# Performance work log

Measured on AMD Instinct MI355X. Metric: run time of the kernel, lower is better.

## Reference

```python
import math
import jax, jax.numpy as jnp
from jax import lax

D_MODEL = 1024
BATCH = 16
SEQ = 256
DEPTH = 2
DEC_BATCH = 8
DEC_SEQ = 4096
PAST_LEN = 512

GRID_W = 64
MIX_WIDTH = D_MODEL
GROUP_WIDTH = MIX_WIDTH // 4
MLA_HEADS = 4
MLA_NOPE = 64
MLA_ROPE = 32
MLA_V = 64
MLA_Q_RANK = 192
MLA_KV_RANK = 128
LRU_WIDTH = GROUP_WIDTH
LRU_BLOCKS = 4
LRU_CONV = 4
LRU_C = 8.0
POOL_WINDOWS = (2, 4, 8, 16)
POOL_CH = GROUP_WIDTH // len(POOL_WINDOWS)
DIFF_HEADS = 4
DIFF_DIM = GROUP_WIDTH // (2 * DIFF_HEADS)
FF_HIDDEN = -(-8 * D_MODEL // (3 * 256)) * 256
ROPE_BASE = 10000.0
Q_BLOCK = 128
EPS = 1e-6
MLA_IN = MLA_Q_RANK + MLA_KV_RANK + MLA_ROPE
LRU_IN = 2 * LRU_WIDTH
POOL_IN = GROUP_WIDTH
DIFF_QK = DIFF_HEADS * 2 * DIFF_DIM
DIFF_IN = 2 * DIFF_QK + DIFF_HEADS * 2 * DIFF_DIM
IN_COLS = MLA_IN + LRU_IN + POOL_IN + DIFF_IN


def _rms(x, g):
    xf = x.astype(jnp.float32)
    y = xf * lax.rsqrt(jnp.mean(xf * xf, axis=-1, keepdims=True) + EPS)
    return (y * g.astype(jnp.float32)).astype(x.dtype)


def _axial_rope(n, rot_dim):
    rows = n // GRID_W
    row = jnp.repeat(jnp.arange(rows), GRID_W).astype(jnp.float32)
    col = jnp.tile(jnp.arange(GRID_W), rows).astype(jnp.float32)
    quarter = rot_dim // 4
    inv = ROPE_BASE ** (-jnp.arange(quarter, dtype=jnp.float32) / quarter)
    ang = jnp.concatenate([row[:, None] * inv, col[:, None] * inv], axis=-1)
    return jnp.cos(ang), jnp.sin(ang)


def _rope(x, cs):
    cos, sin = cs
    half = x.shape[-1] // 2
    shape = (1, x.shape[1]) + (1,) * (x.ndim - 3) + (half,)
    c = cos.reshape(shape).astype(x.dtype)
    s = sin.reshape(shape).astype(x.dtype)
    x1, x2 = x[..., :half], x[..., half:]
    return jnp.concatenate([x1 * c - x2 * s, x1 * s + x2 * c], axis=-1)


def _blockwise(q, fn):
    B, N = q.shape[:2]
    blk = min(Q_BLOCK, N)
    nb = N // blk
    qb = jnp.moveaxis(q.reshape((B, nb, blk) + q.shape[2:]), 1, 0)
    out = lax.map(fn, qb)
    out = jnp.moveaxis(out, 0, 1)
    return out.reshape((B, N) + out.shape[3:])


def _softmax_attention(q, k, v, scale):
    def blk(qb):
        s = jnp.einsum('bqhe,bkhe->bhqk', qb, k).astype(jnp.float32) * scale
        p = jax.nn.softmax(s, axis=-1).astype(v.dtype)
        return jnp.einsum('bhqk,bkhf->bqhf', p, v)
    return _blockwise(q, blk)


def _mla(u, lp, rope_cs, ctx):
    B, N, _ = u.shape
    c_q = u[..., :MLA_Q_RANK]
    c_kv = u[..., MLA_Q_RANK:MLA_Q_RANK + MLA_KV_RANK]
    k_r = u[..., MLA_Q_RANK + MLA_KV_RANK:]
    q = (_rms(c_q, lp['mla_q_norm_g']) @ lp['mla_w_uq']).reshape(B, N, MLA_HEADS, MLA_NOPE + MLA_ROPE)
    q_nope, q_rope = q[..., :MLA_NOPE], q[..., MLA_NOPE:]
    kv_lat = _rms(c_kv, lp['mla_kv_norm_g'])
    if ctx is None:
        lat_all, kr_all = kv_lat, k_r
    else:
        q_rope = _rope(q_rope, rope_cs)
        lat_all = jnp.concatenate([ctx[0], kv_lat], axis=1)
        kr_all = jnp.concatenate([ctx[1], _rope(k_r, rope_cs)], axis=1)
    K = lat_all.shape[1]
    kv = (lat_all @ lp['mla_w_ukv']).reshape(B, K, MLA_HEADS, MLA_NOPE + MLA_V)
    k = jnp.concatenate([kv[..., :MLA_NOPE],
                         jnp.broadcast_to(kr_all[:, :, None, :], (B, K, MLA_HEADS, MLA_ROPE))], axis=-1)
    v = kv[..., MLA_NOPE:]
    qf = jnp.concatenate([q_nope, q_rope], axis=-1)
    o = _softmax_attention(qf, k, v, 1.0 / math.sqrt(MLA_NOPE + MLA_ROPE))
    return o.reshape(B, N, MLA_HEADS * MLA_V), (kv_lat, k_r)


def _conv_centred(x, w, b):
    N = x.shape[1]
    xp = jnp.pad(x, ((0, 0), (1, LRU_CONV - 2), (0, 0)))
    y = b
    for j in range(LRU_CONV):
        y = y + xp[:, j:j + N] * w[j]
    return y


def _lin_combine(e1, e2):
    a1, b1 = e1
    a2, b2 = e2
    return a1 * a2, a2 * b1 + b2


def _rglru(u, lp, h0):
    B, N, _ = u.shape
    xb, gb = u[..., :LRU_WIDTH], u[..., LRU_WIDTH:]
    xc = _conv_centred(xb, lp['lru_conv_w'], lp['lru_conv_b'])
    xg = xc.reshape(B, N, LRU_BLOCKS, LRU_WIDTH // LRU_BLOCKS)

    def gate(w, bias):
        z = jnp.einsum('bngc,zgce->zbnge', xg, w).reshape(2, B, N, LRU_WIDTH) + bias[:, None, None, :]
        return jax.nn.sigmoid(z.astype(jnp.float32))

    r = gate(lp['lru_w_r'], lp['lru_b_r'])
    i = gate(lp['lru_w_i'], lp['lru_b_i'])
    log_a = -LRU_C * r * jax.nn.softplus(-lp['lru_lambda'].astype(jnp.float32))[:, None, None, :]
    a = jnp.exp(log_a)
    bt = jnp.sqrt(1.0 - jnp.exp(2.0 * log_a)) * i * xc.astype(jnp.float32)[None]
    a = jnp.stack([a[0], jnp.flip(a[1], axis=1)])
    bt = jnp.stack([bt[0], jnp.flip(bt[1], axis=1)])
    if h0 is not None:
        bt = bt.at[:, :, 0].add(a[:, :, 0] * jnp.moveaxis(h0, 1, 0).astype(jnp.float32))
    _, h = lax.associative_scan(_lin_combine, (a, bt), axis=2)
    y = (h[0] + jnp.flip(h[1], axis=1)).astype(u.dtype) * jax.nn.gelu(gb)
    final = jnp.moveaxis(h[:, :, -1], 0, 1).astype(u.dtype) if h0 is None else None
    return y, final


def _pool(u, lp):
    B, N, _ = u.shape
    uf = u.astype(jnp.float32)
    cs = jnp.concatenate([jnp.zeros((B, 1, POOL_IN), jnp.float32), jnp.cumsum(uf, axis=1)], axis=1)
    t = jnp.arange(N)
    outs = []
    for g, w in enumerate(POOL_WINDOWS):
        lo = jnp.clip(t - w // 2, 0, N)
        hi = jnp.clip(t + w // 2, 0, N)
        seg = cs[:, :, g * POOL_CH:(g + 1) * POOL_CH]
        mean = (seg[:, hi] - seg[:, lo]) / (hi - lo).astype(jnp.float32)[None, :, None]
        outs.append(mean - uf[..., g * POOL_CH:(g + 1) * POOL_CH])
    d = jnp.stack(outs, axis=2).astype(u.dtype)
    y = jnp.einsum('bngc,gce->bnge', d, lp['pool_w']).reshape(B, N, POOL_IN)
    return y * lp['pool_scale']


def _diff(u, lp, layer_idx, rope_cs, ctx):
    B, N, _ = u.shape
    q = u[..., :DIFF_QK].reshape(B, N, DIFF_HEADS, 2, DIFF_DIM)
    k = u[..., DIFF_QK:2 * DIFF_QK].reshape(B, N, DIFF_HEADS, 2, DIFF_DIM)
    v = u[..., 2 * DIFF_QK:].reshape(B, N, DIFF_HEADS, 2 * DIFF_DIM)
    if ctx is None:
        k_all, v_all = k, v
    else:
        q = _rope(q, rope_cs)
        k_all = jnp.concatenate([ctx[0], _rope(k, rope_cs)], axis=1)
        v_all = jnp.concatenate([ctx[1], v], axis=1)
    lam_init = 0.8 - 0.6 * math.exp(-0.3 * layer_idx)
    lv = lp['diff_lambda'].astype(jnp.float32)
    lam = jnp.exp(jnp.sum(lv[0] * lv[1])) - jnp.exp(jnp.sum(lv[2] * lv[3])) + lam_init
    scale = 1.0 / math.sqrt(DIFF_DIM)

    def blk(qb):
        s = jnp.einsum('bqhce,bkhce->bhcqk', qb, k_all).astype(jnp.float32) * scale
        p = jax.nn.softmax(s, axis=-1)
        att = (p[:, :, 0] - lam * p[:, :, 1]).astype(v_all.dtype)
        return jnp.einsum('bhqk,bkhf->bqhf', att, v_all)

    o = _blockwise(q, blk)
    o = _rms(o, lp['diff_norm_g']) * (1.0 - lam_init)
    return o.reshape(B, N, DIFF_HEADS * 2 * DIFF_DIM), (k, v)


def _layer(x, cond, lp, layer_idx, rope_mla, rope_diff, ctx):
    mod = (jax.nn.silu(cond) @ lp['w_ada'] + lp['b_ada'])[:, None, :]
    sh1, sc1, g1, sh2, sc2, g2 = jnp.split(mod, 6, axis=-1)
    h = _rms(x, lp['norm1_g']) * (1.0 + sc1) + sh1
    u = h @ lp['w_in']
    o1 = MLA_IN
    o2 = o1 + LRU_IN
    o3 = o2 + POOL_IN
    y_mla, (ckv, kr) = _mla(u[..., :o1], lp, rope_mla, None if ctx is None else ctx[0:2])
    y_lru, st = _rglru(u[..., o1:o2], lp, None if ctx is None else ctx[4])
    y_pool = _pool(u[..., o2:o3], lp)
    y_diff, (dk, dv) = _diff(u[..., o3:], lp, layer_idx, rope_diff, None if ctx is None else ctx[2:4])
    mix = jnp.concatenate([y_mla, y_lru, y_pool, y_diff], axis=-1) @ lp['w_out']
    x = x + g1 * mix
    h = _rms(x, lp['norm2_g']) * (1.0 + sc2) + sh2
    gu = h @ lp['w_gu']
    x = x + g2 * ((jax.nn.silu(gu[..., :FF_HIDDEN]) * gu[..., FF_HIDDEN:]) @ lp['w_down'])
    return x, (ckv, kr, dk, dv, st)


def setup_inputs(seed: int = 0) -> dict:
    key = jax.random.key(seed)
    ks = list(jax.random.split(key, 40))

    def nrm(idx, shape, s=1.0):
        return jax.random.normal(ks[idx], shape, jnp.float32) * s

    a_c = jax.random.uniform(ks[30], (DEPTH, 2, LRU_WIDTH), jnp.float32, minval=0.9, maxval=0.999)
    a0 = a_c ** (1.0 / LRU_C)
    lru_lambda = jnp.log(a0) - jnp.log1p(-a0)
    return {
        'x_prompt': nrm(0, (BATCH, SEQ, D_MODEL)),
        'x_sample': nrm(1, (DEC_BATCH, DEC_SEQ, D_MODEL)),
        'cache_mla_ckv': nrm(2, (DEC_BATCH, DEPTH, PAST_LEN, MLA_KV_RANK)),
        'cache_mla_krope': nrm(3, (DEC_BATCH, DEPTH, PAST_LEN, MLA_ROPE)),
        'cache_diff_k': nrm(4, (DEC_BATCH, DEPTH, PAST_LEN, DIFF_HEADS, 2, DIFF_DIM)),
        'cache_diff_v': nrm(5, (DEC_BATCH, DEPTH, PAST_LEN, DIFF_HEADS, 2 * DIFF_DIM)),
        'state_lru': nrm(6, (DEC_BATCH, DEPTH, 2, LRU_WIDTH), 0.5),
        'c': nrm(7, (DEC_BATCH, D_MODEL)),
        'c_ctx': nrm(8, (D_MODEL,)),
        'w_ada': nrm(9, (DEPTH, D_MODEL, 6 * D_MODEL), 0.5 * D_MODEL ** -0.5),
        'b_ada': nrm(10, (DEPTH, 6 * D_MODEL), 0.01),
        'norm1_g': 1.0 + nrm(11, (DEPTH, D_MODEL), 0.01),
        'norm2_g': 1.0 + nrm(12, (DEPTH, D_MODEL), 0.01),
        'w_in': nrm(13, (DEPTH, D_MODEL, IN_COLS), D_MODEL ** -0.5),
        'mla_q_norm_g': 1.0 + nrm(14, (DEPTH, MLA_Q_RANK), 0.01),
        'mla_w_uq': nrm(15, (DEPTH, MLA_Q_RANK, MLA_HEADS * (MLA_NOPE + MLA_ROPE)), MLA_Q_RANK ** -0.5),
        'mla_kv_norm_g': 1.0 + nrm(16, (DEPTH, MLA_KV_RANK), 0.01),
# ... rest of the reference not shown
```

## Files before the change

### kernel.hip

```cpp
#include <hip/hip_runtime.h>
#include <hip/hip_cooperative_groups.h>
#include <cstdio>
namespace cg = cooperative_groups;

#define DI __device__ __forceinline__
typedef unsigned short bf16_t;
typedef short bf16x8 __attribute__((ext_vector_type(8)));
typedef short s16x4 __attribute__((ext_vector_type(4)));
typedef float f32x4 __attribute__((ext_vector_type(4)));
typedef float f32x16 __attribute__((ext_vector_type(16)));
typedef unsigned u32x4 __attribute__((ext_vector_type(4)));
typedef unsigned u32x2 __attribute__((ext_vector_type(2)));
typedef __bf16 bf2_t __attribute__((ext_vector_type(2)));

constexpr int T = 36864, TCTX = 4096, TK = 40960, DM = 1024, NU = 2048, FF = 2816;
constexpr int NTILE = 576;
constexpr float EPS = 1e-6f;
constexpr int LDS_BYTES = 131072;

constexpr size_t OFF_WIN = 0;
constexpr size_t OFF_WOUT = OFF_WIN + (size_t)2 * 2048 * 1024 * 2;
constexpr size_t OFF_WGU = OFF_WOUT + (size_t)2 * 1024 * 1024 * 2;
constexpr size_t OFF_WD = OFF_WGU + (size_t)2 * 5632 * 1024 * 2;
constexpr size_t OFF_WUQ = OFF_WD + (size_t)2 * 1024 * 2816 * 2;
// ... 501 lines not shown
            if (!is_lat && ch >= 8) {
                float* o = p->out + OUT_DK + ((size_t)(b * 2 + l) * 256 + n0 + t) * 256 + (ch - 8) * 32;
#pragma unroll
                for (int i = 0; i < 8; ++i) *(f32x4*)(o + i * 4) = (f32x4){x[i * 4], x[i * 4 + 1], x[i * 4 + 2], x[i * 4 + 3]};
            }
            if (is_lat) {
                const int n = n0 + t;
#pragma unroll
                for (int i = 0; i < 4; ++i) {
                    const f32x4 c = *(const f32x4*)(RC + n * 16 + i * 4), s = *(const f32x4*)(RS + n * 16 + i * 4);
#pragma unroll
                    for (int j = 0; j < 4; ++j) { const float x1 = x[i * 4 + j], x2 = x[16 + i * 4 + j]; x[i * 4 + j] = x1 * c[j] - x2 * s[j]; x[16 + i * 4 + j] = x1 * s[j] + x2 * c[j]; }
                }
            }
            const float sc = (ch < 8) ? 0.17677669529663687f * 1.4426950408889634f : 1.0f;
            bf16_t* dst = (ch < 8) ? Qd + (size_t)(row0 + t) * 256 + ch * 32 : Kd + ((size_t)(ch - 8) * TK + krow0 + t) * 32;
#pragma unroll
            for (int i = 0; i < 4; ++i) {
                u32x4 o; o.x = pk_bf16(x[i * 8] * sc, x[i * 8 + 1] * sc); o.y = pk_bf16(x[i * 8 + 2] * sc, x[i * 8 + 3] * sc); o.z = pk_bf16(x[i * 8 + 4] * sc, x[i * 8 + 5] * sc); o.w = pk_bf16(x[i * 8 + 6] * sc, x[i * 8 + 7] * sc);
                *(u32x4*)(dst + i * 8) = o;
            }
        }
#pragma unroll
        for (int it = 0; it < 4; ++it) {
            const int id = tid + 512 * it; const int t = id >> 5, cc = id & 31;
            const u32x4 v = *(const u32x4*)(U + (size_t)(row0 + t) * NU + 1632 + cc * 8);
            *(u32x4*)(Vs + t * 264 + cc * 8) = v;
            if (!is_lat) {
                float* o = p->out + OUT_DV + ((size_t)(b * 2 + l) * 256 + n0 + t) * 256 + cc * 8;
                *(f32x4*)o = (f32x4){bflo(v.x), bfhi(v.x), bflo(v.y), bfhi(v.y)}; *(f32x4*)(o + 4) = (f32x4){bflo(v.z), bfhi(v.z), bflo(v.w), bfhi(v.w)};
            }
        }
    } else {
        const int j0 = (idx & 7) * 64;
        {
            const int t = tid >> 3, hc = tid & 7;
            const float* src = p->in[4] + (((size_t)b * 2 + l) * 512 + j0 + t) * 256 + hc * 32;
            bf16_t* dst = Kd + ((size_t)hc * TK + krow0 + t) * 32;
#pragma unroll
            for (int i = 0; i < 4; ++i) {
                const f32x4 a = *(const f32x4*)(src + i * 8), c = *(const f32x4*)(src + i * 8 + 4);
                u32x4 o; o.x = pk_bf16(a.x, a.y); o.y = pk_bf16(a.z, a.w); o.z = pk_bf16(c.x, c.y); o.w = pk_bf16(c.z, c.w);
                *(u32x4*)(dst + i * 8) = o;
            }
        }
#pragma unroll
        for (int it = 0; it < 8; ++it) {
            const int id = tid + 512 * it; const int t = id >> 6, c4 = id & 63;
            const f32x4 a = *(const f32x4*)(p->in[5] + (((size_t)b * 2 + l) * 512 + j0 + t) * 256 + c4 * 4);
            *(u32x2*)(Vs + t * 264 + c4 * 4) = pk4(a);
        }
    }
    __syncthreads();
    {
        const int c = tid & 255, th = tid >> 8;
        const bf16_t* vs = Vs + c + (th * 32) * 264;
        unsigned w[16];
#pragma unroll
        for (int j = 0; j < 16; ++j) w[j] = (unsigned)vs[(2 * j) * 264] | ((unsigned)vs[(2 * j + 1) * 264] << 16);
        bf16_t* dst = Vdt + ((size_t)(c >> 6) * 64 + (c & 63)) * TK + krow0 + th * 32;
#pragma unroll
        for (int i = 0; i < 2; ++i) {
            *(u32x4*)(dst + i * 16) = (u32x4){w[i * 8], w[i * 8 + 1], w[i * 8 + 4], w[i * 8 + 5]};
            *(u32x4*)(dst + i * 16 + 8) = (u32x4){w[i * 8 + 2], w[i * 8 + 3], w[i * 8 + 6], w[i * 8 + 7]};
        }
    }
}

DI void prep_pool(PP p, int l, int tt, unsigned char* sm) {
    asm volatile("" : "+s"(p));
    unsigned char* ws = p->ws;
    bf16_t* Ps = (bf16_t*)sm;
    bf16_t* Dd = (bf16_t*)(sm + 40960);
    const bf16_t* U = (const bf16_t*)(ws + OFF_U);
    bf16_t* MIX = (bf16_t*)(ws + OFF_H);
    const int tid = ltid(), lane = tid & 63, wave = tid >> 6, fr = lane & 15, fq = lane >> 4;
    const TileInfo ti = tile_info(tt);
    __syncthreads();
#pragma unroll
    for (int it = 0; it < 5; ++it) {
        const int id = tid + 512 * it; const int j = id >> 5, cc = id & 31; const int pos = ti.n0 - 8 + j;
        u32x4 v = {0u, 0u, 0u, 0u};
        if (pos >= 0 && pos < ti.seqlen) v = *(const u32x4*)(U + (size_t)(ti.row0 - 8 + j) * NU + 864 + cc * 8);
        *(u32x4*)(Ps + j * 256 + cc * 8) = v;
    }
    __syncthreads();
    {
        const int c = tid & 255, th = tid >> 8, g = c >> 6, half = 1 << g;
        float s = 0.f;
        for (int j = -half; j < half; ++j) s += bf2f(Ps[(th * 32 + 8 + j) * 256 + c]);
        for (int q = 0; q < 32; ++q) {
            const int t = th * 32 + q, pos = ti.n0 + t;
            const int lo = max(pos - half, 0), hi = min(pos + half, ti.seqlen);
            const float self = bf2f(Ps[(t + 8) * 256 + c]);
            const float d = s / (float)(hi - lo) - self;
            Dd[t * 264 + c] = (bf16_t)(pk_bf16(d, d) & 0xffffu);
            s += bf2f(Ps[(t + 8 + half) * 256 + c]) - bf2f(Ps[(t + 8 - half) * 256 + c]);
        }
    }
    __syncthreads();
    {
        const int g = wave >> 1, ntb = (wave & 1) * 2;
        f32x4 acc[4][2] = {};
        const bf16_t* Wp = (const bf16_t*)(ws + OFF_WPOOL) + (size_t)(l * 4 + g) * 4096;
#pragma unroll
        for (int ks = 0; ks < 2; ++ks) {
            bf16x8 bfr[2];
#pragma unroll
            for (int nt = 0; nt < 2; ++nt) bfr[nt] = *(const bf16x8*)(Wp + ((ntb + nt) * 16 + fr) * 64 + ks * 32 + fq * 8);
#pragma unroll
            for (int m = 0; m < 4; ++m) {
                const bf16x8 a = *(const bf16x8*)(Dd + (m * 16 + fr) * 264 + g * 64 + ks * 32 + fq * 8);
#pragma unroll
                for (int nt = 0; nt < 2; ++nt) acc[m][nt] = MFMA16(bfr[nt], a, acc[m][nt]);
            }
        }
#pragma unroll
        for (int nt = 0; nt < 2; ++nt) {
            const int e = (ntb + nt) * 16 + 4 * fq; const f32x4 sc = *(const f32x4*)(p->in[26] + l * 256 + g * 64 + e);
#pragma unroll
            for (int m = 0; m < 4; ++m) *(u32x2*)(MIX + (size_t)(ti.row0 + m * 16 + fr) * 1024 + 512 + g * 64 + e) = pk4(acc[m][nt] * sc);
        }
    }
}

DI void lru_item(PP p, int l, int tt, int g, int pass, unsigned char* sm) {
    asm volatile("" : "+s"(p));
    unsigned char* ws = p->ws;
    float* Xb = (float*)sm;
    float* Xc = (float*)(sm + 17408);
    bf16_t* Xcb = (bf16_t*)(sm + 33792);
    float* As = (float*)(sm + 43008);
    float* Bs = (float*)(sm + 75776);
    const bf16_t* U = (const bf16_t*)(ws + OFF_U);
    bf16_t* MIX = (bf16_t*)(ws + OFF_H);
    float* AGGA = (float*)(ws + OFF_AGG); float* AGGB = AGGA + (size_t)2 * NTILE * 256;
    const int tid = ltid(), lane = tid & 63, wave = tid >> 6, fr = lane & 15, fq = lane >> 4;
    const TileInfo ti = tile_info(tt);
    __syncthreads();
    float hcar = 0.f;
    if (pass == 2) {
        float* AG = (float*)(sm + 43008);
        const int nf = tt - ti.seq_first, nb = ti.seq_nt - 1 - nf;
        for (int id = tid; id < (ti.seq_nt - 1) * 128; id += 512) {
            const int slot = id >> 7, ab = (id >> 6) & 1, e = id & 63;
            int z, tile; if (slot < nf) { z = 0; tile = ti.seq_first + slot; } else { z = 1; tile = ti.seq_first + ti.seq_nt - 1 - (slot - nf); }
            AG[id] = (ab ? AGGB : AGGA)[((size_t)z * NTILE + tile) * 256 + g * 64 + e];
        }
        __syncthreads();
        if (tid < 128) {
            const int z = tid >> 6, e = tid & 63;
            float h = ti.is_lat ? p->in[6][(size_t)((ti.b * 2 + l) * 2 + z) * 256 + g * 64 + e] : 0.f;
            const int start = z ? nf : 0, cnt = z ? nb : nf;
            for (int s_ = start; s_ < start + cnt; ++s_) h = AG[s_ * 128 + e] * h + AG[s_ * 128 + 64 + e];
            hcar = h;
        }
    }
    for (int id = tid; id < 536; id += 512) {
        const int j = id >> 3, cc = id & 7; const int pos = ti.n0 - 1 + j;
        f32x4 a = {0.f, 0.f, 0.f, 0.f}, c = {0.f, 0.f, 0.f, 0.f};
        if (pos >= 0 && pos < ti.seqlen) {
            const u32x4 r = *(const u32x4*)(U + (size_t)(ti.row0 - 1 + j) * NU + 352 + g * 64 + cc * 8);
            a = (f32x4){bflo(r.x), bfhi(r.x), bflo(r.y), bfhi(r.y)}; c = (f32x4){bflo(r.z), bfhi(r.z), bflo(r.w), bfhi(r.w)};
        }
        *(f32x4*)(Xb + j * 64 + cc * 8) = a; *(f32x4*)(Xb + j * 64 + cc * 8 + 4) = c;
    }
    __syncthreads();
    {
        const int e = tid & 63, tq = tid >> 6; const float* cw = p->in[18] + (size_t)l * 4 * 256 + g * 64 + e;
        const float w0 = cw[0], w1 = cw[256], w2 = cw[512], w3 = cw[768], bias = p->in[19][l * 256 + g * 64 + e];
#pragma unroll
        for (int i = 0; i < 8; ++i) {
            const int t = tq * 8 + i;
            const float xc = bias + w0 * Xb[t * 64 + e] + w1 * Xb[(t + 1) * 64 + e] + w2 * Xb[(t + 2) * 64 + e] + w3 * Xb[(t + 3) * 64 + e];
            Xc[t * 64 + e] = xc; Xcb[t * 72 + e] = (bf16_t)(pk_bf16(xc, xc) & 0xffffu);
        }
    }
    __syncthreads();
    {
        const int z = wave >> 2, eb = wave & 3;
        const bf16_t* Wl = (const bf16_t*)(ws + OFF_WLRU) + ((size_t)(l * 4 + g) * 256 + z * 128 + eb * 32) * 64;
        f32x4 acc[4][2] = {};
#pragma unroll
        for (int ks = 0; ks < 2; ++ks) {
            bf16x8 bfr[2];
#pragma unroll
            for (int ty = 0; ty < 2; ++ty) bfr[ty] = *(const bf16x8*)(Wl + (ty * 16 + fr) * 64 + ks * 32 + fq * 8);
#pragma unroll
            for (int m = 0; m < 4; ++m) {
                const bf16x8 a = *(const bf16x8*)(Xcb + (m * 16 + fr) * 72 + ks * 32 + fq * 8);
#pragma unroll
                for (int ty = 0; ty < 2; ++ty) acc[m][ty] = MFMA16(bfr[ty], a, acc[m][ty]);
            }
        }
        const int ch0 = g * 64 + eb * 16 + 4 * fq;
        const f32x4 br = *(const f32x4*)(p->in[21] + (l * 2 + z) * 256 + ch0), bi = *(const f32x4*)(p->in[23] + (l * 2 + z) * 256 + ch0);
        const f32x4 lam = *(const f32x4*)(p->in[24] + (l * 2 + z) * 256 + ch0);
        f32x4 lac;
#pragma unroll
        for (int j = 0; j < 4; ++j) lac[j] = -8.0f * log1pf(expf(-lam[j]));
#pragma unroll
        for (int m = 0; m < 4; ++m) {
            const int t = m * 16 + fr; const f32x4 xcv = *(const f32x4*)(Xc + t * 64 + eb * 16 + 4 * fq);
            f32x4 av, bv;
#pragma unroll
            for (int j = 0; j < 4; ++j) {
                const float r = sigmoidf_(acc[m][0][j] + br[j]), ii = sigmoidf_(acc[m][1][j] + bi[j]);
                const float la = lac[j] * r; av[j] = __expf(la); bv[j] = sqrtf(fmaxf(-expm1f(2.0f * la), 0.f)) * ii * xcv[j];
            }
            *(f32x4*)(As + (z * 64 + t) * 64 + eb * 16 + 4 * fq) = av; *(f32x4*)(Bs + (z * 64 + t) * 64 + eb * 16 + 4 * fq) = bv;
        }
    }
    __syncthreads();
    if (tid < 128) {
        const int z = tid >> 6, e = tid & 63, ch = g * 64 + e;
        const float* a_ = As + z * 4096 + e; float* b_ = Bs + z * 4096 + e;
        if (pass == 1) {
            float h = 0.f, P = 1.f;
            if (z == 0) { for (int t = 0; t < 64; ++t) { const float a = a_[t * 64]; h = a * h + b_[t * 64]; P *= a; } }
            else { for (int t = 63; t >= 0; --t) { const float a = a_[t * 64]; h = a * h + b_[t * 64]; P *= a; } }
            AGGA[((size_t)z * NTILE + tt) * 256 + ch] = P; AGGB[((size_t)z * NTILE + tt) * 256 + ch] = h;
        } else {
            float h = hcar;
            if (z == 0) {
                for (int t = 0; t < 64; ++t) { h = a_[t * 64] * h + b_[t * 64]; b_[t * 64] = h; }
                if (!ti.is_lat && tt == ti.seq_first + ti.seq_nt - 1) p->out[OUT_ST + (size_t)((ti.b * 2 + l) * 2 + 0) * 256 + ch] = h;
            } else {
                for (int t = 63; t >= 0; --t) { h = a_[t * 64] * h + b_[t * 64]; b_[t * 64] = h; }
                if (!ti.is_lat && tt == ti.seq_first) p->out[OUT_ST + (size_t)((ti.b * 2 + l) * 2 + 1) * 256 + ch] = h;
            }
        }
    }
    if (pass == 2) {
        __syncthreads();
        const int t = tid >> 3, e0 = (tid & 7) * 8;
        const u32x4 gb = *(const u32x4*)(U + (size_t)(ti.row0 + t) * NU + 608 + g * 64 + e0);
        const f32x4 hf0 = *(const f32x4*)(Bs + t * 64 + e0), hf1 = *(const f32x4*)(Bs + t * 64 + e0 + 4);
        const f32x4 hb0 = *(const f32x4*)(Bs + 4096 + t * 64 + e0), hb1 = *(const f32x4*)(Bs + 4096 + t * 64 + e0 + 4);
        u32x4 o;
        o.x = pk_bf16((hf0.x + hb0.x) * gelu_tanh(bflo(gb.x)), (hf0.y + hb0.y) * gelu_tanh(bfhi(gb.x)));
        o.y = pk_bf16((hf0.z + hb0.z) * gelu_tanh(bflo(gb.y)), (hf0.w + hb0.w) * gelu_tanh(bfhi(gb.y)));
        o.z = pk_bf16((hf1.x + hb1.x) * gelu_tanh(bflo(gb.z)), (hf1.y + hb1.y) * gelu_tanh(bfhi(gb.z)));
        o.w = pk_bf16((hf1.z + hb1.z) * gelu_tanh(bflo(gb.w)), (hf1.w + hb1.w) * gelu_tanh(bfhi(gb.w)));
        *(u32x4*)(MIX + (size_t)(ti.row0 + t) * 1024 + 256 + g * 64 + e0) = o;
    }
}

DI bf16x8 pack8(const f32x16& x, int s) {
    u32x4 pk;
    if (s == 0) { pk.x = pk_bf16(x[0], x[1]); pk.y = pk_bf16(x[2], x[3]); pk.z = pk_bf16(x[4], x[5]); pk.w = pk_bf16(x[6], x[7]); }
    else { pk.x = pk_bf16(x[8], x[9]); pk.y = pk_bf16(x[10], x[11]); pk.z = pk_bf16(x[12], x[13]); pk.w = pk_bf16(x[14], x[15]); }
    return __builtin_bit_cast(bf16x8, pk);
}
constexpr float ATT_THR = 8.0f;
template <int DQK, int NMAP>
DI void attn_core(const bf16_t* __restrict__ Qrow0, const bf16_t* __restrict__ Qrow1, const bf16_t* __restrict__ Kb0, const bf16_t* __restrict__ Kb1,
                  const bf16_t* __restrict__ Vb, const int nk, unsigned char* sm, f32x16 (&O)[NMAP][2], float (&l_out)[NMAP]) {
    constexpr int KS = (DQK == 96) ? 208 : 80;
    constexpr int CPR = DQK / 8;
    constexpr int KCH = 64 * CPR;
    constexpr int NKC = NMAP * KCH;
    constexpr int KBYTES = NMAP * 64 * KS;
    constexpr int BUF = KBYTES + 64 * 144;
    constexpr int NKS = DQK / 16;
    const int tid = ltid(), lane = tid & 63, r = lane & 31, h = lane >> 5;
    bf16x8 Qf[NMAP][NKS];
#pragma unroll
    for (int ks = 0; ks < NKS; ++ks) { Qf[0][ks] = *(const bf16x8*)(Qrow0 + ks * 16 + h * 8); if (NMAP == 2) Qf[NMAP - 1][ks] = *(const bf16x8*)(Qrow1 + ks * 16 + h * 8); }
    f32x16 NEGM; float l_run[NMAP], m_run[NMAP]; bf16x8 QM[NMAP];
    const bf16x8 ONEF = __builtin_bit_cast(bf16x8, (u32x4){h == 0 ? 0x3F80u : 0u, 0u, 0u, 0u});
#pragma unroll
    for (int i = 0; i < 16; ++i) NEGM[i] = 0.f;
#pragma unroll
    for (int mp = 0; mp < NMAP; ++mp) { l_run[mp] = 0.f; m_run[mp] = 0.f; QM[mp] = __builtin_bit_cast(bf16x8, (u32x4){0u, 0u, 0u, 0u});
#pragma unroll
        for (int i = 0; i < 16; ++i) { O[mp][0][i] = 0.f; O[mp][1][i] = 0.f; } }
    const int nt = nk >> 6;
    u32x4 kreg0[2], kreg1[2], vreg[2];
    kreg0[0] = kreg0[1] = kreg1[0] = kreg1[1] = (u32x4){0u, 0u, 0u, 0u};
    const int c0map = tid / KCH, c0w = tid % KCH;
    const bf16_t* kg0 = (c0map == 0 ? Kb0 : Kb1) + c0w * 8;
    const int kl0 = c0map * 64 * KS + (c0w / CPR) * KS + (c0w % CPR) * 16;
    const int c1w = (512 + tid) % KCH;
    const bf16_t* kg1 = Kb0 + (512 + tid) * 8;
    const int kl1 = (c1w / CPR) * KS + (c1w % CPR) * 16 + ((512 + tid) / KCH) * 64 * KS;
    const bf16_t* vg = Vb + (size_t)(tid >> 3) * TK + (tid & 7) * 8;
    const int vl = KBYTES + (tid >> 3) * 144 + (tid & 7) * 16;
#define ATT_GLOAD(set_, it_) do { kreg0[set_] = *(const u32x4*)(kg0 + (size_t)(it_) * 64 * DQK); \
        if (NKC > 512 && tid < NKC - 512) kreg1[set_] = *(const u32x4*)(kg1 + (size_t)(it_) * 64 * DQK); \
        vreg[set_] = *(const u32x4*)(vg + (it_) * 64); } while (0)
#define ATT_LSTORE(set_) do { unsigned char* kb_ = sm + (set_) * BUF; \
        *(u32x4*)(kb_ + kl0) = kreg0[set_]; \
        if (NKC > 512 && tid < NKC - 512) *(u32x4*)(kb_ + kl1) = kreg1[set_]; \
        *(u32x4*)(kb_ + vl) = vreg[set_]; } while (0)
    __syncthreads();
    ATT_GLOAD(0, 0); ATT_GLOAD(1, 1); ATT_LSTORE(0);
    __syncthreads();
    for (int it0 = 0; it0 < nt; it0 += 2) {
#pragma unroll
      for (int hf = 0; hf < 2; ++hf) {
        const int it = it0 + hf;
        if (it + 2 < nt) ATT_GLOAD(hf, it + 2);
        const unsigned char* kb = sm + hf * BUF; const unsigned char* vb = kb + KBYTES;
        bf16x8 P[NMAP][2][2];
#pragma unroll
        for (int mp = 0; mp < NMAP; ++mp) {
            const unsigned char* kbm = kb + mp * 64 * KS;
            f32x16 S0, S1;
            if (NMAP == 2) {
                f32x16 Z;
#pragma unroll
                for (int i = 0; i < 16; ++i) Z[i] = 0.f;
                S0 = MFMA32(ONEF, QM[mp], Z); S1 = S0;
            }
#pragma unroll
            for (int ks = 0; ks < NKS; ++ks) {
                const bf16x8 a0 = *(const bf16x8*)(kbm + r * KS + ks * 32 + h * 16);
                const bf16x8 a1 = *(const bf16x8*)(kbm + (32 + r) * KS + ks * 32 + h * 16);
                if (NMAP == 1 && ks == 0) { S0 = MFMA32(a0, Qf[mp][0], NEGM); S1 = MFMA32(a1, Qf[mp][0], NEGM); }
                else { S0 = MFMA32(a0, Qf[mp][ks], S0); S1 = MFMA32(a1, Qf[mp][ks], S1); }
            }
            float mx = S0[0];
#pragma unroll
            for (int i = 0; i < 16; ++i) { mx = fmaxf(mx, S0[i]); mx = fmaxf(mx, S1[i]); }
            if (it == 0 || __any(mx > ATT_THR)) {
                const float mxf = fmaxf(mx, xshfl(mx, 32));
                float d = (it == 0) ? mxf : fmaxf(mxf, 0.f);
                if (NMAP == 2) { const float mnew = bflo(pk_bf16(m_run[mp] + d, 0.f)); d = mnew - m_run[mp]; m_run[mp] = mnew; QM[mp] = __builtin_bit_cast(bf16x8, (u32x4){h == 0 ? (pk_bf16(-mnew, 0.f) & 0xffffu) : 0u, 0u, 0u, 0u}); }
                const float sc = (it == 0) ? 1.f : __builtin_amdgcn_exp2f(-d);
                l_run[mp] *= sc;
#pragma unroll
                for (int i = 0; i < 16; ++i) { S0[i] -= d; S1[i] -= d; O[mp][0][i] *= sc; O[mp][1][i] *= sc; if (NMAP == 1) NEGM[i] -= d; }
            }
            float ls = 0.f;
#pragma unroll
            for (int i = 0; i < 16; ++i) { S0[i] = __builtin_amdgcn_exp2f(S0[i]); S1[i] = __builtin_amdgcn_exp2f(S1[i]); ls += S0[i] + S1[i]; }
            l_run[mp] += ls;
            P[mp][0][0] = pack8(S0, 0); P[mp][0][1] = pack8(S0, 1); P[mp][1][0] = pack8(S1, 0); P[mp][1][1] = pack8(S1, 1);
        }
#pragma unroll
        for (int kt = 0; kt < 2; ++kt)
#pragma unroll
            for (int s = 0; s < 2; ++s) {
#pragma unroll
                for (int dt = 0; dt < 2; ++dt) {
                    const bf16x8 va = *(const bf16x8*)(vb + (dt * 32 + r) * 144 + (kt * 32 + 16 * s + 8 * h) * 2);
#pragma unroll
                    for (int mp = 0; mp < NMAP; ++mp) O[mp][dt] = MFMA32(va, P[mp][kt][s], O[mp][dt]);
                }
            }
        if (it + 1 < nt) ATT_LSTORE(1 - hf);
        __syncthreads();
      }
    }
#pragma unroll
    for (int mp = 0; mp < NMAP; ++mp) l_out[mp] = l_run[mp] + xshfl(l_run[mp], 32);
#undef ATT_GLOAD
#undef ATT_LSTORE
}

DI void attn_mla_item(PP p, int q0row, int kbase, int nk, int head, unsigned char* sm) {
    asm volatile("" : "+s"(p));
    unsigned char* ws = p->ws;
    const int tid = ltid(), lane = tid & 63, wave = tid >> 6, r = lane & 31, h = lane >> 5;
    const int qrow = q0row + 32 * wave + r;
    const bf16_t* Qrow = (const bf16_t*)(ws + OFF_QM) + (size_t)qrow * 384 + head * 96;
    const bf16_t* Kb = (const bf16_t*)(ws + OFF_KM) + ((size_t)head * TK + kbase) * 96;
    const bf16_t* Vb = (const bf16_t*)(ws + OFF_VT) + (size_t)head * 64 * TK + kbase;
    f32x16 O[1][2]; float lt[1];
    attn_core<96, 1>(Qrow, Qrow, Kb, Kb, Vb, nk, sm, O, lt);
    const float inv = 1.0f / lt[0];
    bf16_t* dst = (bf16_t*)(ws + OFF_H) + (size_t)qrow * 1024 + head * 64;
#pragma unroll
    for (int dt = 0; dt < 2; ++dt)
#pragma unroll
        for (int g4 = 0; g4 < 4; ++g4) {
            const f32x4 v = {O[0][dt][g4 * 4] * inv, O[0][dt][g4 * 4 + 1] * inv, O[0][dt][g4 * 4 + 2] * inv, O[0][dt][g4 * 4 + 3] * inv};
            *(u32x2*)(dst + dt * 32 + 8 * g4 + 4 * h) = pk4(v);
        }
}

DI void attn_diff_item(PP p, int l, int q0row, int kbase, int nk, int head, unsigned char* sm) {
    asm volatile("" : "+s"(p));
    unsigned char* ws = p->ws;
    const int tid = ltid(), lane = tid & 63, wave = tid >> 6, r = lane & 31, h = lane >> 5;
    const int qrow = q0row + 32 * wave + r;
    const bf16_t* Vb = (const bf16_t*)(ws + OFF_VDT) + (size_t)head * 64 * TK + kbase;
    const bf16_t* Q0 = (const bf16_t*)(ws + OFF_QD) + (size_t)qrow * 256 + (head * 2) * 32;
    const bf16_t* K0 = (const bf16_t*)(ws + OFF_KD) + ((size_t)(head * 2) * TK + kbase) * 32;
    f32x16 O[2][2]; float lt[2];
    attn_core<32, 2>(Q0, Q0 + 32, K0, K0 + (size_t)TK * 32, Vb, nk, sm, O, lt);
    int ll = l; asm volatile("" : "+s"(ll));
    const float lam_init = (ll == 0) ? 0.2f : 0.35550906759f;
    float lam;
    {
        const float* lv = p->in[27] + l * 128; const int e = lane & 31;
        float p1 = lv[e] * lv[32 + e], p2 = lv[64 + e] * lv[96 + e];
        p1 += xshfl(p1, 16); p1 += xshfl(p1, 8); p1 += xshfl(p1, 4); p1 += xshfl(p1, 2); p1 += xshfl(p1, 1);
        p2 += xshfl(p2, 16); p2 += xshfl(p2, 8); p2 += xshfl(p2, 4); p2 += xshfl(p2, 2); p2 += xshfl(p2, 1);
        lam = expf(p1) - expf(p2) + lam_init;
    }
    const float i1 = 1.0f / lt[0], i2 = lam / lt[1];
    float ss = 0.f;
#pragma unroll
    for (int dt = 0; dt < 2; ++dt)
#pragma unroll
        for (int i = 0; i < 16; ++i) { const float o = O[0][dt][i] * i1 - O[1][dt][i] * i2; O[0][dt][i] = o; ss += o * o; }
    ss += xshfl(ss, 32);
    const float rn = rsqrtf(ss * (1.0f / 64.0f) + EPS) * (1.0f - lam_init);
    const float* gn = p->in[28] + l * 64;
    bf16_t* dst = (bf16_t*)(ws + OFF_H) + (size_t)qrow * 1024 + 768 + head * 64;
#pragma unroll
    for (int dt = 0; dt < 2; ++dt)
#pragma unroll
        for (int g4 = 0; g4 < 4; ++g4) {
            const int d = dt * 32 + 8 * g4 + 4 * h; const f32x4 gv = *(const f32x4*)(gn + d);
            const f32x4 v = {O[0][dt][g4 * 4] * rn * gv.x, O[0][dt][g4 * 4 + 1] * rn * gv.y, O[0][dt][g4 * 4 + 2] * rn * gv.z, O[0][dt][g4 * 4 + 3] * rn * gv.w};
            *(u32x2*)(dst + d) = pk4(v);
        }
}

#ifndef REP_MASK
#define REP_MASK 0u
#endif
#ifndef PH_MASK
#define PH_MASK 0xffffffffu
#endif
#define PHM(k) ((PH_MASK >> (k)) & 1u)
template <int L, int SUB>
DI void run_sub(unsigned char* lds) {
    PP p = (PP)__builtin_amdgcn_kernarg_segment_ptr(); asm volatile("" : "+s"(p));
    unsigned char* ws = p->ws;
    const int G = lgdim(), bx = lbid();
    constexpr int l = L;
#define MODP ((const float*)(ws + OFF_MOD) + (size_t)l * 9 * 6144)
#define XA ((l == 0) ? p->in[0] : (const float*)p->out)
#define XB ((l == 0) ? p->in[1] - (size_t)TCTX * 1024 : (const float*)p->out)
    if (SUB == 0) {
        if (PHM(1)) norm_phase(XA, XB, (bf16_t*)(ws + OFF_H), p->in[11] + l * 1024, MODP, 0, 1024);
    } else if (SUB == 1) {
        EpiU E{(bf16_t*)(ws + OFF_U)};
        if (PHM(2)) gemm_phase((const bf16_t*)(ws + OFF_H), (const bf16_t*)(ws + OFF_WIN) + (size_t)l * 2048 * 1024, 2048, 1024, (bf16_t*)lds, E);
    } else if (SUB == 2) {
        for (int idx = bx; idx < 4160; idx += G) {
            if (idx < 576) { if (PHM(10)) prep_mla(p, l, 0, idx, lds); }
            else if (idx < 640) { if (PHM(10)) prep_mla(p, l, 1, idx - 576, lds); }
            else if (idx < 1216) { if (PHM(11)) prep_diff(p, l, 0, idx - 640, lds); }
            else if (idx < 1280) { if (PHM(11)) prep_diff(p, l, 1, idx - 1216, lds); }
            else if (idx < 1856) { if (PHM(12)) prep_pool(p, l, idx - 1280, lds); }
            else if (PHM(13)) { const int q = idx - 1856; lru_item(p, l, q >> 2, q & 3, 1, lds); }
        }
    } else if (SUB == 3) {
        for (int idx = bx; idx < 3456; idx += G) {
            if (idx < 1024) {
                const int q = idx & 511; const int b = q >> 6, hd = (q >> 4) & 3, qb = q & 15;
                const int q0row = TCTX + b * 4096 + qb * 256, kbase = 4096 + b * 4608;
                if (idx < 512) { if (PHM(14)) attn_mla_item(p, q0row, kbase, 4608, hd, lds); }
                else if (PHM(15)) attn_diff_item(p, l, q0row, kbase, 4608, hd, lds);
            } else if (idx < 1152) {
                const int q = (idx - 1024) & 63; const int s = q >> 2, hd = q & 3;
                if (idx < 1088) { if (PHM(14)) attn_mla_item(p, s * 256, s * 256, 256, hd, lds); }
                else if (PHM(15)) attn_diff_item(p, l, s * 256, s * 256, 256, hd, lds);
            } else if (PHM(13)) { const int q = idx - 1152; lru_item(p, l, q >> 2, q & 3, 2, lds); }
        }
    } else if (SUB == 4) {
        EpiRes E{XA, XB, p->out, MODP + 2048};
        if (PHM(5)) gemm_phase((const bf16_t*)(ws + OFF_H), (const bf16_t*)(ws + OFF_WOUT) + (size_t)l * 1024 * 1024, 1024, 1024, (bf16_t*)lds, E);
    } else if (SUB == 5) {
        if (PHM(1)) norm_phase(p->out, p->out, (bf16_t*)(ws + OFF_H), p->in[12] + l * 1024, MODP, 3072, 4096);
    } else if (SUB == 6) {
        EpiSwiGLU E{(bf16_t*)(ws + OFF_ACT)};
        if (PHM(7)) gemm_phase((const bf16_t*)(ws + OFF_H), (const bf16_t*)(ws + OFF_WGU) + (size_t)l * 5632 * 1024, 5632, 1024, (bf16_t*)lds, E);
    } else {
        EpiRes E{p->out, p->out, p->out, MODP + 5120};
        if (PHM(8)) gemm_phase((const bf16_t*)(ws + OFF_ACT), (const bf16_t*)(ws + OFF_WD) + (size_t)l * 1024 * 2816, 1024, 2816, (bf16_t*)lds, E);
    }
#undef MODP
#undef XA
#undef XB
}
#define RUN_SUB(L_, S_) do { run_sub<L_, S_>(lds); if ((REP_MASK >> (1 + S_)) & 1u) { grid.sync(); run_sub<L_, S_>(lds); } grid.sync(); } while (0)

__global__ void __launch_bounds__(512) fwd_megakernel(Params pk) {
    extern __shared__ __attribute__((aligned(16))) unsigned char lds[];
    cg::grid_group grid = cg::this_grid();
    {
        PP p = (PP)__builtin_amdgcn_kernarg_segment_ptr(); asm volatile("" : "+s"(p));
        if (PHM(0)) p0_phase(p, lds);
    }
    grid.sync();
    RUN_SUB(0, 0); RUN_SUB(0, 1); RUN_SUB(0, 2); RUN_SUB(0, 3); RUN_SUB(0, 4); RUN_SUB(0, 5); RUN_SUB(0, 6); RUN_SUB(0, 7);
    RUN_SUB(1, 0); RUN_SUB(1, 1); RUN_SUB(1, 2); RUN_SUB(1, 3); RUN_SUB(1, 4); RUN_SUB(1, 5); RUN_SUB(1, 6); RUN_SUB(1, 7);
    {
        PP p = (PP)__builtin_amdgcn_kernarg_segment_ptr(); asm volatile("" : "+s"(p));
        if (PHM(9)) final_norm_phase(p->out, p->in[32]);
    }
}

#ifndef N_LAUNCH_MODE
#define N_LAUNCH_MODE 1
#endif

extern "C" void kernel_launch(void* const* d_in, const int* in_sizes, int n_in, void* d_out, int out_size, void* d_ws, size_t ws_size, hipStream_t stream) {
    static int grid_blocks = 0;
    if (!grid_blocks) {
        int dev = 0, cus = 0, per_cu = 0;
        hipGetDevice(&dev);
        hipDeviceGetAttribute(&cus, hipDeviceAttributeMultiprocessorCount, dev);
        hipFuncSetAttribute((const void*)fwd_megakernel, hipFuncAttributeMaxDynamicSharedMemorySize, LDS_BYTES);
        hipOccupancyMaxActiveBlocksPerMultiprocessor(&per_cu, (const void*)fwd_megakernel, 512, LDS_BYTES);
        if (per_cu < 1) per_cu = 1;
        grid_blocks = cus * per_cu;
        if (ws_size < WS_END) fprintf(stderr, "kernel_launch: workspace too small: %zu < %zu\n", ws_size, (size_t)WS_END);
    }
    Params p{};
    for (int i = 0; i < 33; ++i) p.in[i] = (const float*)d_in[i];
    p.out = (float*)d_out; p.ws = (unsigned char*)d_ws;
    p.ph_lo = 0; p.ph_hi = 18;
    void* args[] = {&p};
    hipError_t e = hipLaunchCooperativeKernel((const void*)fwd_megakernel, dim3(grid_blocks), dim3(512), args, LDS_BYTES, stream);
    if (e != hipSuccess) fprintf(stderr, "cooperative launch failed: %s (grid %d)\n", hipGetErrorString(e), grid_blocks);
}
```

Before: 4.327 ms.

## Use triple-buffered direct global-to-LDS loads in attention core and tune LRU scan

Result: faster. 4.241 ms (-2.0%).

```diff
diff --git a/kernel.hip b/kernel.hip
--- a/kernel.hip
+++ b/kernel.hip
@@ -677,7 +677,15 @@
             const int z = tid >> 6, e = tid & 63;
             float h = ti.is_lat ? p->in[6][(size_t)((ti.b * 2 + l) * 2 + z) * 256 + g * 64 + e] : 0.f;
             const int start = z ? nf : 0, cnt = z ? nb : nf;
-            for (int s_ = start; s_ < start + cnt; ++s_) h = AG[s_ * 128 + e] * h + AG[s_ * 128 + 64 + e];
+            int s_ = start;
+            for (; s_ + 16 <= start + cnt; s_ += 16) {
+                float ca[16], cb[16];
+#pragma unroll
+                for (int i = 0; i < 16; ++i) { ca[i] = AG[(s_ + i) * 128 + e]; cb[i] = AG[(s_ + i) * 128 + 64 + e]; }
+#pragma unroll
+                for (int i = 0; i < 16; ++i) h = ca[i] * h + cb[i];
+            }
+            for (; s_ < start + cnt; ++s_) h = AG[s_ * 128 + e] * h + AG[s_ * 128 + 64 + e];
             hcar = h;
         }
     }
@@ -731,7 +739,7 @@
 #pragma unroll
             for (int j = 0; j < 4; ++j) {
                 const float r = sigmoidf_(acc[m][0][j] + br[j]), ii = sigmoidf_(acc[m][1][j] + bi[j]);
-                const float la = lac[j] * r; av[j] = __expf(la); bv[j] = sqrtf(fmaxf(-expm1f(2.0f * la), 0.f)) * ii * xcv[j];
+                const float la = lac[j] * r; const float a = __expf(la); av[j] = a; bv[j] = __builtin_amdgcn_sqrtf(fmaxf(1.0f - a * a, 0.f)) * ii * xcv[j];
             }
             *(f32x4*)(As + (z * 64 + t) * 64 + eb * 16 + 4 * fq) = av; *(f32x4*)(Bs + (z * 64 + t) * 64 + eb * 16 + 4 * fq) = bv;
         }
@@ -740,20 +748,22 @@
     if (tid < 128) {
         const int z = tid >> 6, e = tid & 63, ch = g * 64 + e;
         const float* a_ = As + z * 4096 + e; float* b_ = Bs + z * 4096 + e;
-        if (pass == 1) {
-            float h = 0.f, P = 1.f;
-            if (z == 0) { for (int t = 0; t < 64; ++t) { const float a = a_[t * 64]; h = a * h + b_[t * 64]; P *= a; } }
-            else { for (int t = 63; t >= 0; --t) { const float a = a_[t * 64]; h = a * h + b_[t * 64]; P *= a; } }
-            AGGA[((size_t)z * NTILE + tt) * 256 + ch] = P; AGGB[((size_t)z * NTILE + tt) * 256 + ch] = h;
-        } else {
-            float h = hcar;
-            if (z == 0) {
-                for (int t = 0; t < 64; ++t) { h = a_[t * 64] * h + b_[t * 64]; b_[t * 64] = h; }
-                if (!ti.is_lat && tt == ti.seq_first + ti.seq_nt - 1) p->out[OUT_ST + (size_t)((ti.b * 2 + l) * 2 + 0) * 256 + ch] = h;
-            } else {
-                for (int t = 63; t >= 0; --t) { h = a_[t * 64] * h + b_[t * 64]; b_[t * 64] = h; }
-                if (!ti.is_lat && tt == ti.seq_first) p->out[OUT_ST + (size_t)((ti.b * 2 + l) * 2 + 1) * 256 + ch] = h;
-            }
+        float h = (pass == 2) ? hcar : 0.f, P = 1.f;
+        for (int bt = 0; bt < 4; ++bt) {
+            float av[16], bv[16];
+#pragma unroll
+            for (int i = 0; i < 16; ++i) { const int k = bt * 16 + i; const int t = z ? 63 - k : k; av[i] = a_[t * 64]; bv[i] = b_[t * 64]; }
+#pragma unroll
+            for (int i = 0; i < 16; ++i) { h = av[i] * h + bv[i]; P *= av[i]; bv[i] = h; }
+            if (pass == 2) {
+#pragma unroll
+                for (int i = 0; i < 16; ++i) { const int k = bt * 16 + i; const int t = z ? 63 - k : k; b_[t * 64] = bv[i]; }
+            }
+        }
+        if (pass == 1) { AGGA[((size_t)z * NTILE + tt) * 256 + ch] = P; AGGB[((size_t)z * NTILE + tt) * 256 + ch] = h; }
+        else if (!ti.is_lat) {
+            if (z == 0 && tt == ti.seq_first + ti.seq_nt - 1) p->out[OUT_ST + (size_t)((ti.b * 2 + l) * 2 + 0) * 256 + ch] = h;
+            if (z == 1 && tt == ti.seq_first) p->out[OUT_ST + (size_t)((ti.b * 2 + l) * 2 + 1) * 256 + ch] = h;
         }
     }
     if (pass == 2) {
@@ -801,36 +811,53 @@
 #pragma unroll
         for (int i = 0; i < 16; ++i) { O[mp][0][i] = 0.f; O[mp][1][i] = 0.f; } }
     const int nt = nk >> 6;
-    u32x4 kreg0[2], kreg1[2], vreg[2];
-    kreg0[0] = kreg0[1] = kreg1[0] = kreg1[1] = (u32x4){0u, 0u, 0u, 0u};
-    const int c0map = tid / KCH, c0w = tid % KCH;
-    const bf16_t* kg0 = (c0map == 0 ? Kb0 : Kb1) + c0w * 8;
-    const int kl0 = c0map * 64 * KS + (c0w / CPR) * KS + (c0w % CPR) * 16;
-    const int c1w = (512 + tid) % KCH;
-    const bf16_t* kg1 = Kb0 + (512 + tid) * 8;
-    const int kl1 = (c1w / CPR) * KS + (c1w % CPR) * 16 + ((512 + tid) / KCH) * 64 * KS;
-    const bf16_t* vg = Vb + (size_t)(tid >> 3) * TK + (tid & 7) * 8;
-    const int vl = KBYTES + (tid >> 3) * 144 + (tid & 7) * 16;
-#define ATT_GLOAD(set_, it_) do { kreg0[set_] = *(const u32x4*)(kg0 + (size_t)(it_) * 64 * DQK); \
-        if (NKC > 512 && tid < NKC - 512) kreg1[set_] = *(const u32x4*)(kg1 + (size_t)(it_) * 64 * DQK); \
-        vreg[set_] = *(const u32x4*)(vg + (it_) * 64); } while (0)
-#define ATT_LSTORE(set_) do { unsigned char* kb_ = sm + (set_) * BUF; \
-        *(u32x4*)(kb_ + kl0) = kreg0[set_]; \
-        if (NKC > 512 && tid < NKC - 512) *(u32x4*)(kb_ + kl1) = kreg1[set_]; \
-        *(u32x4*)(kb_ + vl) = vreg[set_]; } while (0)
-    __syncthreads();
-    ATT_GLOAD(0, 0); ATT_GLOAD(1, 1); ATT_LSTORE(0);
-    __syncthreads();
-    for (int it0 = 0; it0 < nt; it0 += 2) {
-#pragma unroll
-      for (int hf = 0; hf < 2; ++hf) {
-        const int it = it0 + hf;
-        if (it + 2 < nt) ATT_GLOAD(hf, it + 2);
-        const unsigned char* kb = sm + hf * BUF; const unsigned char* vb = kb + KBYTES;
+    constexpr int KCPR = CPR + 1;
+    constexpr int KPIECES = NMAP * KCPR;
+    constexpr int NPIECE = KPIECES + 9;
+    static_assert(NPIECE * 1024 == BUF && NPIECE <= 24, "LDS image");
+    const int wave_u = __builtin_amdgcn_readfirstlane(tid >> 6);
+    const bf16_t* psrc[3]; int pstride[3]; int plds[3];
+#pragma unroll
+    for (int j = 0; j < 3; ++j) {
+        const int pc = wave_u * 3 + j;
+        if (pc < KPIECES) {
+            const int slot = pc * 64 + lane; const int row = slot / KCPR, part = slot % KCPR; const int key = row & 63;
+            psrc[j] = ((NMAP == 2 && row >= 64) ? Kb1 : Kb0) + key * DQK + (part < CPR ? part : CPR - 1) * 8; pstride[j] = 64 * DQK; plds[j] = pc * 1024;
+        } else if (pc < NPIECE) {
+            const int slot = (pc - KPIECES) * 64 + lane; const int d = slot / 9, part = slot % 9;
+            psrc[j] = Vb + (size_t)d * TK + (part < 8 ? part : 7) * 8; pstride[j] = 64; plds[j] = pc * 1024;
+        } else { psrc[j] = Kb0 + lane * 8; pstride[j] = 0; plds[j] = 3 * BUF; }
+    }
+#define ATT_ISSUE(it_, buf_) do { _Pragma("unroll") for (int j_ = 0; j_ < 3; ++j_) \
+        __builtin_amdgcn_global_load_lds((const unsigned*)(psrc[j_] + (size_t)(it_) * pstride[j_]), (unsigned*)(sm + (plds[j_] == 3 * BUF ? 0 : (buf_) * BUF) + plds[j_] + lane * 16), 16, 0, 0); } while (0)
+#define ATT_BARRIER asm volatile("s_barrier" ::: "memory")
+    __syncthreads();
+    ATT_ISSUE(0, 0); ATT_ISSUE(1, 1);
+    asm volatile("s_waitcnt vmcnt(3)" ::: "memory");
+    ATT_BARRIER;
+    int b0 = 0, b1 = 1, b2 = 2;
+    for (int it = 0; it < nt; ++it) {
+      {
+        if (it + 2 < nt) ATT_ISSUE(it + 2, b2);
+        const unsigned char* kb = sm + b0 * BUF; const unsigned char* vb = kb + KBYTES;
         bf16x8 P[NMAP][2][2];
+        bf16x8 kf[NMAP][2][NKS];
+#pragma unroll
+        for (int mp = 0; mp < NMAP; ++mp)
+#pragma unroll
+            for (int ks = 0; ks < NKS; ++ks) {
+                kf[mp][0][ks] = *(const bf16x8*)(kb + mp * 64 * KS + r * KS + ks * 32 + h * 16);
+                kf[mp][1][ks] = *(const bf16x8*)(kb + mp * 64 * KS + (32 + r) * KS + ks * 32 + h * 16);
+            }
+        bf16x8 vf[2][2][2];
+#pragma unroll
+        for (int kt = 0; kt < 2; ++kt)
+#pragma unroll
+            for (int s = 0; s < 2; ++s)
+#pragma unroll
+                for (int dt = 0; dt < 2; ++dt) vf[kt][s][dt] = *(const bf16x8*)(vb + (dt * 32 + r) * 144 + (kt * 32 + 16 * s + 8 * h) * 2);
 #pragma unroll
         for (int mp = 0; mp < NMAP; ++mp) {
-            const unsigned char* kbm = kb + mp * 64 * KS;
             f32x16 S0, S1;
             if (NMAP == 2) {
                 f32x16 Z;
@@ -840,10 +867,8 @@
             }
 #pragma unroll
             for (int ks = 0; ks < NKS; ++ks) {
-                const bf16x8 a0 = *(const bf16x8*)(kbm + r * KS + ks * 32 + h * 16);
-                const bf16x8 a1 = *(const bf16x8*)(kbm + (32 + r) * KS + ks * 32 + h * 16);
-                if (NMAP == 1 && ks == 0) { S0 = MFMA32(a0, Qf[mp][0], NEGM); S1 = MFMA32(a1, Qf[mp][0], NEGM); }
-                else { S0 = MFMA32(a0, Qf[mp][ks], S0); S1 = MFMA32(a1, Qf[mp][ks], S1); }
+                if (NMAP == 1 && ks == 0) { S0 = MFMA32(kf[mp][0][0], Qf[mp][0], NEGM); S1 = MFMA32(kf[mp][1][0], Qf[mp][0], NEGM); }
+                else { S0 = MFMA32(kf[mp][0][ks], Qf[mp][ks], S0); S1 = MFMA32(kf[mp][1][ks], Qf[mp][ks], S1); }
             }
             float mx = S0[0];
 #pragma unroll
@@ -869,19 +894,19 @@
             for (int s = 0; s < 2; ++s) {
 #pragma unroll
                 for (int dt = 0; dt < 2; ++dt) {
-                    const bf16x8 va = *(const bf16x8*)(vb + (dt * 32 + r) * 144 + (kt * 32 + 16 * s + 8 * h) * 2);
-#pragma unroll
-                    for (int mp = 0; mp < NMAP; ++mp) O[mp][dt] = MFMA32(va, P[mp][kt][s], O[mp][dt]);
+#pragma unroll
+                    for (int mp = 0; mp < NMAP; ++mp) O[mp][dt] = MFMA32(vf[kt][s][dt], P[mp][kt][s], O[mp][dt]);
                 }
             }
-        if (it + 1 < nt) ATT_LSTORE(1 - hf);
-        __syncthreads();
+        if (it + 2 < nt) asm volatile("s_waitcnt vmcnt(3)" ::: "memory"); else asm volatile("s_waitcnt vmcnt(0)" ::: "memory");
+        ATT_BARRIER;
+        { const int t_ = b0; b0 = b1; b1 = b2; b2 = t_; }
       }
     }
 #pragma unroll
     for (int mp = 0; mp < NMAP; ++mp) l_out[mp] = l_run[mp] + xshfl(l_run[mp], 32);
-#undef ATT_GLOAD
-#undef ATT_LSTORE
+#undef ATT_ISSUE
+#undef ATT_BARRIER
 }
 
 DI void attn_mla_item(PP p, int q0row, int kbase, int nk, int head, unsigned char* sm) {
@@ -976,7 +1001,8 @@
             else if (PHM(13)) { const int q = idx - 1856; lru_item(p, l, q >> 2, q & 3, 1, lds); }
         }
     } else if (SUB == 3) {
-        for (int idx = bx; idx < 3456; idx += G) {
+        const int vbx = ((G & 7) == 0) ? (bx & 7) * (G >> 3) + (bx >> 3) : bx;
+        for (int idx = vbx; idx < 3456; idx += G) {
             if (idx < 1024) {
                 const int q = idx & 511; const int b = q >> 6, hd = (q >> 4) & 3, qb = q & 15;
                 const int q0row = TCTX + b * 4096 + qb * 256, kbase = 4096 + b * 4608;
```
